# Kernel tuning notes

Measured on AMD Instinct MI355X. Metric: run time of the kernel, lower is better.

Reference implementation:

```python
"""One inference step of a single-layer hybrid decoder: parallel RetNet retention and GLA
branches merged by per-channel sigmoid gates, then a gated ConvFFN channel mixer.

Inputs:
  x_prompt   (BATCH, SEQ, D_MODEL)          new prompt sequences, positions 0..SEQ-1
  x_sample   (DEC_BATCH, DEC_SEQ, D_MODEL)  new tokens at positions PAST_LEN..PAST_LEN+DEC_SEQ-1
  state_ret  (DEPTH, DEC_BATCH, RET_HEADS, RET_DK, RET_DV)  retention recurrent state
  state_gla  (DEPTH, DEC_BATCH, GLA_HEADS, GLA_DK, GLA_DV)  GLA recurrent state
  cache_conv (DEPTH, DEC_BATCH, CONV_WIDTH-1, D_FF)         last up-projected rows of the ConvFFN
  followed by the weights (leading DEPTH axis) and the final norm gain.

Outputs (tuple):
  y_prompt          (BATCH, SEQ, D_MODEL)
  y_sample          (DEC_BATCH, DEC_SEQ, D_MODEL)
  ret_state_prompt  (DEPTH, BATCH, RET_HEADS, RET_DK, RET_DV)
  ret_state_sample  (DEPTH, DEC_BATCH, RET_HEADS, RET_DK, RET_DV)
  gla_state_prompt  (DEPTH, BATCH, GLA_HEADS, GLA_DK, GLA_DV)
  gla_state_sample  (DEPTH, DEC_BATCH, GLA_HEADS, GLA_DK, GLA_DV)
  conv_prompt       (DEPTH, BATCH, CONV_WIDTH-1, D_FF)
  conv_sample       (DEPTH, DEC_BATCH, CONV_WIDTH-1, D_FF)
"""
import jax, jax.numpy as jnp
from jax import lax

D_MODEL = 1024
BATCH = 8
SEQ = 2048
DEPTH = 1
DEC_BATCH = 128
DEC_SEQ = 4
PAST_LEN = 16384

RET_HEADS = 4
RET_DK = 128
RET_DV = 128
GLA_HEADS = 4
GLA_DK = 64
GLA_DV = 128
GLA_GATE_RANK = 16
GLA_GATE_TAU = 16.0
D_FF = 2816
CONV_WIDTH = 3
CHUNK = 64
ROPE_BASE = 10000.0
EPS = 1e-6

SPLIT_SIZES = (RET_HEADS * RET_DK, RET_HEADS * RET_DK, RET_HEADS * RET_DV, RET_HEADS * RET_DV,
               GLA_HEADS * GLA_DK, GLA_HEADS * GLA_DK, GLA_HEADS * GLA_DV, GLA_HEADS * GLA_DV,
               GLA_GATE_RANK, D_MODEL, D_MODEL)
D_IN = (2 * RET_HEADS * RET_DK + 2 * RET_HEADS * RET_DV + 2 * GLA_HEADS * GLA_DK
        + 2 * GLA_HEADS * GLA_DV + GLA_GATE_RANK + 2 * D_MODEL)


def rmsnorm(x, g):
    xf = x.astype(jnp.float32)
    y = xf * lax.rsqrt(jnp.mean(xf * xf, axis=-1, keepdims=True) + EPS)
    return (y * g.astype(jnp.float32)).astype(x.dtype)


def group_rmsnorm(o, g):
    B, L, H, dv = o.shape
    of = o.astype(jnp.float32)
    y = of * lax.rsqrt(jnp.mean(of * of, axis=-1, keepdims=True) + EPS)
    y = y.reshape(B, L, H * dv) * g.astype(jnp.float32)
    return y.astype(o.dtype)


def rotary(t, pos):
    half = t.shape[-1] // 2
    inv = ROPE_BASE ** (-jnp.arange(half, dtype=jnp.float32) / half)
    ang = pos[:, None] * inv[None, :]
    cos = jnp.cos(ang)[None, :, None, :]
    sin = jnp.sin(ang)[None, :, None, :]
    tf = t.astype(jnp.float32)
    t1, t2 = tf[..., :half], tf[..., half:]
    out = jnp.concatenate([t1 * cos - t2 * sin, t1 * sin + t2 * cos], axis=-1)
    return out.astype(t.dtype)


def chunked_gated_linear(q, k, v, log_a, s0):
    '''Per-token causal recurrence S_t = diag(a_t) S_{t-1} + k_t^T v_t, o_t = q_t S_t,
    evaluated in chunks. q,k,log_a: (B,L,H,dk); v: (B,L,H,dv); s0: (B,H,dk,dv).'''
    B, L, H, dk = q.shape
    dv = v.shape[-1]
    C = CHUNK if L % CHUNK == 0 else L
    n = L // C

    def to_chunks(t):
        return t.astype(jnp.float32).reshape(B, n, C, H, t.shape[-1]).transpose(1, 0, 3, 2, 4)

    qc, kc, vc, ac = to_chunks(q), to_chunks(k), to_chunks(v), to_chunks(log_a)
    mask = jnp.tril(jnp.ones((C, C), dtype=bool))

    def step(S, inp):
        qi, ki, vi, ai = inp
        b = jnp.cumsum(ai, axis=2)
        b_last = b[:, :, -1:, :]
        q_dec = qi * jnp.exp(b)
        k_dec = ki * jnp.exp(-b)
        scores = jnp.einsum('bhid,bhjd->bhij', q_dec, k_dec)
        scores = jnp.where(mask, scores, 0.0)
        o = (jnp.einsum('bhij,bhjv->bhiv', scores, vi)
             + jnp.einsum('bhid,bhdv->bhiv', q_dec, S))
        k_tail = ki * jnp.exp(b_last - b)
        S_new = (jnp.exp(b_last[:, :, 0, :])[..., None] * S
                 + jnp.einsum('bhjd,bhjv->bhdv', k_tail, vi))
        return S_new, o

    S, o = lax.scan(step, s0.astype(jnp.float32), (qc, kc, vc, ac))
    o = o.transpose(1, 0, 3, 2, 4).reshape(B, L, H, dv)
    return o.astype(v.dtype), S.astype(s0.dtype)


def causal_dwconv(u, prev, w, b):
    L = u.shape[1]
    ext = jnp.concatenate([prev.astype(u.dtype), u], axis=1)
    out = b + ext[:, 0:L] * w[0]
    for i in range(1, CONV_WIDTH):
        out = out + ext[:, i:i + L] * w[i]
    return out, ext[:, -(CONV_WIDTH - 1):]


def split_cols(p):
    outs, start = [], 0
    for s in SPLIT_SIZES:
        outs.append(p[..., start:start + s])
        start += s
    return outs


def layer(x, pos, s_ret, s_gla, conv_prev, ln1, w_in, w_gate_up, b_gate_up, g_ret, g_gla,
          w_ret_out, w_gla_out, w_o, ln2, w_up, conv_w, conv_b, w_down):
    B, L, _ = x.shape
    n = rmsnorm(x, ln1)
    proj = n @ w_in
    rq, rk, rv, rg, gq, gk, gv, gg, ga, m_r, m_g = split_cols(proj)

    rq = rotary(rq.reshape(B, L, RET_HEADS, RET_DK), pos)
    rk = rotary(rk.reshape(B, L, RET_HEADS, RET_DK), pos) * (RET_DK ** -0.5)
    rv = rv.reshape(B, L, RET_HEADS, RET_DV)
    log_gamma = jnp.log(1.0 - 2.0 ** (-5.0 - jnp.arange(RET_HEADS, dtype=jnp.float32)))
    log_g = jnp.broadcast_to(log_gamma[None, None, :, None], (B, L, RET_HEADS, RET_DK))
    o_r, s_ret_new = chunked_gated_linear(rq, rk, rv, log_g, s_ret)
    y_r = (group_rmsnorm(o_r, g_ret) * jax.nn.silu(rg)) @ w_ret_out

    z = (ga @ w_gate_up + b_gate_up).astype(jnp.float32)
    log_a = (jax.nn.log_sigmoid(z) / GLA_GATE_TAU).reshape(B, L, GLA_HEADS, GLA_DK)
    gq = gq.reshape(B, L, GLA_HEADS, GLA_DK) * (GLA_DK ** -0.5)
    gk = gk.reshape(B, L, GLA_HEADS, GLA_DK)
    gv = gv.reshape(B, L, GLA_HEADS, GLA_DV)
    o_g, s_gla_new = chunked_gated_linear(gq, gk, gv, log_a, s_gla)
    y_g = (group_rmsnorm(o_g, g_gla) * jax.nn.silu(gg)) @ w_gla_out

    mix = jax.nn.sigmoid(m_r) * y_r + jax.nn.sigmoid(m_g) * y_g
    h = x + mix @ w_o

    n2 = rmsnorm(h, ln2)
    up = n2 @ w_up
    u, vv = up[..., :D_FF], up[..., D_FF:]
    uc, conv_tail = causal_dwconv(u, conv_prev, conv_w, conv_b)
    h = h + (jax.nn.gelu(uc, approximate=False) * vv) @ w_down
    return h, s_ret_new, s_gla_new, conv_tail


def setup_inputs(seed: int = 0) -> dict:
    key = jax.random.key(seed)
    ks = jax.random.split(key, 24)
    f32 = jnp.float32

    def nrm(k, shape, scale):
        return jax.random.normal(k, shape, f32) * scale

    def gain(k, shape):
        return 1.0 + 0.02 * jax.random.normal(k, shape, f32)

    return {
        'x_prompt': nrm(ks[0], (BATCH, SEQ, D_MODEL), 1.0),
        'x_sample': nrm(ks[1], (DEC_BATCH, DEC_SEQ, D_MODEL), 1.0),
        'state_ret': nrm(ks[2], (DEPTH, DEC_BATCH, RET_HEADS, RET_DK, RET_DV), 0.3),
        'state_gla': nrm(ks[3], (DEPTH, DEC_BATCH, GLA_HEADS, GLA_DK, GLA_DV), 0.3),
        'cache_conv': nrm(ks[4], (DEPTH, DEC_BATCH, CONV_WIDTH - 1, D_FF), 1.0),
        'ln1': gain(ks[5], (DEPTH, D_MODEL)),
        'w_in': nrm(ks[6], (DEPTH, D_MODEL, D_IN), D_MODEL ** -0.5),
        'w_gate_up': nrm(ks[7], (DEPTH, GLA_GATE_RANK, GLA_HEADS * GLA_DK), GLA_GATE_RANK ** -0.5),
        'b_gate_up': nrm(ks[8], (DEPTH, GLA_HEADS * GLA_DK), 0.1),
        'g_ret': gain(ks[9], (DEPTH, RET_HEADS * RET_DV)),
        'g_gla': gain(ks[10], (DEPTH, GLA_HEADS * GLA_DV)),
        'w_ret_out': nrm(ks[11], (DEPTH, RET_HEADS * RET_DV, D_MODEL), (RET_HEADS * RET_DV) ** -0.5),
        'w_gla_out': nrm(ks[12], (DEPTH, GLA_HEADS * GLA_DV, D_MODEL), (GLA_HEADS * GLA_DV) ** -0.5),
        'w_o': nrm(ks[13], (DEPTH, D_MODEL, D_MODEL), D_MODEL ** -0.5),
        'ln2': gain(ks[14], (DEPTH, D_MODEL)),
        'w_up': nrm(ks[15], (DEPTH, D_MODEL, 2 * D_FF), D_MODEL ** -0.5),
        'conv_w': nrm(ks[16], (DEPTH, CONV_WIDTH, D_FF), CONV_WIDTH ** -0.5),
        'conv_b': nrm(ks[17], (DEPTH, D_FF), 0.02),
        'w_down': nrm(ks[18], (DEPTH, D_FF, D_MODEL), D_FF ** -0.5),
        'ln_f': gain(ks[19], (D_MODEL,)),
    }


def reference(x_prompt, x_sample, state_ret, state_gla, cache_conv, ln1, w_in, w_gate_up,
              b_gate_up, g_ret, g_gla, w_ret_out, w_gla_out, w_o, ln2, w_up, conv_w, conv_b,
              w_down, ln_f):
    Bp, Lp, _ = x_prompt.shape
    Ls = x_sample.shape[1]
    dt = x_prompt.dtype
    pos_p = jnp.arange(Lp, dtype=jnp.float32)
    pos_s = PAST_LEN + jnp.arange(Ls, dtype=jnp.float32)

    hp, hs = x_prompt, x_sample
    rp, rs, gp, gs, cp, cs = [], [], [], [], [], []
    for l in range(DEPTH):
        wl = (ln1[l], w_in[l], w_gate_up[l], b_gate_up[l], g_ret[l], g_gla[l], w_ret_out[l],
              w_gla_out[l], w_o[l], ln2[l], w_up[l], conv_w[l], conv_b[l], w_down[l])
        zr = jnp.zeros((Bp, RET_HEADS, RET_DK, RET_DV), dt)
        zg = jnp.zeros((Bp, GLA_HEADS, GLA_DK, GLA_DV), dt)
        zc = jnp.zeros((Bp, CONV_WIDTH - 1, D_FF), dt)
        hp, sr_p, sg_p, cv_p = layer(hp, pos_p, zr, zg, zc, *wl)
        hs, sr_s, sg_s, cv_s = layer(hs, pos_s, state_ret[l], state_gla[l], cache_conv[l], *wl)
        rp.append(sr_p); rs.append(sr_s)
        gp.append(sg_p); gs.append(sg_s)
        cp.append(cv_p); cs.append(cv_s)

    y_prompt = rmsnorm(hp, ln_f)
    y_sample = rmsnorm(hs, ln_f)
    return (y_prompt, y_sample, jnp.stack(rp), jnp.stack(rs), jnp.stack(gp), jnp.stack(gs),
            jnp.stack(cp), jnp.stack(cs))
```

## Files before the change

kernel.hip:

```cpp
#include <hip/hip_runtime.h>
#include <hip/hip_cooperative_groups.h>
#include <cstdio>
namespace cg = cooperative_groups;

#define LAS __attribute__((address_space(3)))
#define DI __device__ __forceinline__
typedef unsigned short bf16_t;
typedef short bf16x8 __attribute__((ext_vector_type(8)));
typedef short s16x4 __attribute__((ext_vector_type(4)));
typedef float f32x4 __attribute__((ext_vector_type(4)));
typedef float f32x2 __attribute__((ext_vector_type(2)));
typedef float f32x16 __attribute__((ext_vector_type(16)));
typedef unsigned u32x4 __attribute__((ext_vector_type(4)));
typedef unsigned u32x2 __attribute__((ext_vector_type(2)));
typedef __bf16 bf16x2_t __attribute__((ext_vector_type(2)));

constexpr int T_TOK = 16896, TP = 16384, DM = 1024, DIN = 5648, NPROJ = 5632, DFF = 2816, NUP = 5632;
constexpr float EPS = 1e-6f;
constexpr size_t OUT_Y = 0, OUT_RSP = 17301504, OUT_RSS = OUT_RSP + 524288, OUT_GSP = OUT_RSS + 8388608, OUT_GSS = OUT_GSP + 262144,
                 OUT_CP = OUT_GSS + 4194304, OUT_CS = OUT_CP + 45056, OUT_END = OUT_CS + 720896;
constexpr size_t WS_WIN = 0, WS_WMIX = WS_WIN + (size_t)NPROJ * DM * 2, WS_WO = WS_WMIX + (size_t)DM * DM * 2, WS_WUP = WS_WO + (size_t)DM * DM * 2,
                 WS_WDN = WS_WUP + (size_t)NUP * DM * 2, WS_PROJ = WS_WDN + (size_t)DM * DFF * 2;
constexpr size_t SEG512 = (size_t)T_TOK * 512 * 2, SEG256 = (size_t)T_TOK * 256 * 2, SEG1024 = (size_t)T_TOK * 1024 * 2;
constexpr size_t PQ_R = WS_PROJ, PK_R = PQ_R + SEG512, PV_R = PK_R + SEG512, PG_R = PV_R + SEG512, PQ_G = PG_R + SEG512, PK_G = PQ_G + SEG256,
                 PV_G = PK_G + SEG256, PG_G = PV_G + SEG512, PM_R = PG_G + SEG512, PM_G = PM_R + SEG1024, WS_PROJ_END = PM_G + SEG1024;
constexpr size_t WS_MIX = PQ_R;
constexpr size_t WS_PART = WS_PROJ + (size_t)T_TOK * DFF * 2;
static_assert(WS_PART + (size_t)88 * 65536 * 4 <= WS_PROJ_END, "partials");
constexpr size_t WS_ACT = WS_PROJ;
constexpr size_t WS_SH = WS_PROJ_END;
constexpr size_t WS_RSTD1 = WS_SH + SEG1024, WS_SSQ2 = WS_RSTD1 + (size_t)T_TOK * 4, WS_EBL = WS_SSQ2 + (size_t)T_TOK * 4,
                 WS_ROPEC = WS_EBL + (size_t)384 * 256 * 4, WS_ROPES = WS_ROPEC + (size_t)2052 * 64 * 4, WS_BAR = WS_ROPES + (size_t)2052 * 64 * 4, WS_END = WS_BAR + 16384;
static_assert(WS_PROJ_END - WS_PROJ == (size_t)T_TOK * NPROJ * 2, "proj layout");
static_assert(WS_END <= (size_t)256 * 1024 * 1024, "workspace");
constexpr int LDS_BYTES = 131072 + 4096 + 16;

struct Params {
    const float *x_prompt, *x_sample, *state_ret, *state_gla, *cache_conv, *ln1, *w_in, *w_gate_up, *b_gate_up, *g_ret, *g_gla, *w_ret_out, *w_gla_out,
        *w_o, *ln2, *w_up, *conv_w, *conv_b, *w_down, *ln_f;
    float* out; unsigned char* ws;
};

DI unsigned pk2(float lo, float hi) { f32x2 v = {lo, hi}; bf16x2_t b = __builtin_convertvector(v, bf16x2_t); return __builtin_bit_cast(unsigned, b); }
DI float bflo(unsigned w) { return __uint_as_float(w << 16); }
DI float bfhi(unsigned w) { return __uint_as_float(w & 0xffff0000u); }
DI float wave_sum(float v) {
#pragma unroll
    for (int o = 1; o < 64; o <<= 1) v += __shfl_xor(v, o);
    return v;
}
DI float sigmoidf_(float x) { return __builtin_amdgcn_rcpf(1.f + __expf(-x)); }
DI const float* x_row(const Params& p, int tok) { return tok < TP ? p.x_prompt + (size_t)tok * DM : p.x_sample + (size_t)(tok - TP) * DM; }
#define LDS_WAIT() asm volatile("s_waitcnt lgkmcnt(0)" ::: "memory")

#define XB_TMO      128
#define XB_XCNT(j)  (256  + 64 * (j))
#define XB_XSUB(j)  (1280 + 64 * (j))
#define XB_XGEN(j)  (2304 + 64 * (j))
#define XB_TOP      3328
#define XB_TOPGEN   3392
#define XCD_BAR_WORDS 3456
#define XB_SPIN_CAP (1u << 22)
DI unsigned xb_ld(unsigned* p) { return __hip_atomic_load(p, __ATOMIC_RELAXED, __HIP_MEMORY_SCOPE_AGENT); }
DI unsigned xb_add(unsigned* p, unsigned v) { return __hip_atomic_fetch_add(p, v, __ATOMIC_RELAXED, __HIP_MEMORY_SCOPE_AGENT); }
DI unsigned xb_xcc_id() { return (unsigned)__builtin_amdgcn_s_getreg((3 << 11) | 20) & 0xFu; }
#define XB_SPIN(cond, bar) do { unsigned _sp = 0; while (cond) { __builtin_amdgcn_s_sleep(1); \
    if ((++_sp & 255u) == 0u) { if (xb_ld(&(bar)[XB_TMO])) break; if (_sp > XB_SPIN_CAP) { atomicAdd(&(bar)[XB_TMO], 1u); break; } } } } while (0)
struct XcdBarrier { unsigned* bar; unsigned x; volatile LAS unsigned* st; };
DI XcdBarrier xcd_barrier_post(unsigned* bar, volatile LAS unsigned* st) {
    XcdBarrier b; b.bar = bar; b.x = xb_xcc_id(); b.st = st;
    if (threadIdx.x == 0) (void)xb_add(&bar[XB_XCNT(b.x)], 1u);
    return b;
}
DI void xcd_barrier_complete(unsigned* bar, unsigned x, unsigned& nloc, unsigned& nx) {
    const unsigned G = gridDim.x * gridDim.y * gridDim.z;
    unsigned sum, cnt, mine, sp = 0u;
    for (;;) {
        sum = 0u; cnt = 0u; mine = 0u;
#pragma unroll
        for (unsigned j = 0; j < 16; ++j) { const unsigned c = xb_ld(&bar[XB_XCNT(j)]); sum += c; cnt += (c > 0u) ? 1u : 0u; mine = (j == x) ? c : mine; }
        if (sum == G) break;
        __builtin_amdgcn_s_sleep(1);
        if ((++sp & 255u) == 0u) { if (xb_ld(&bar[XB_TMO])) break; if (sp > XB_SPIN_CAP) { atomicAdd(&bar[XB_TMO], 1u); break; } }
    }
    nloc = mine > 0u ? mine : 1u; nx = cnt > 0u ? cnt : 1u;
}
DI void xcd_barrier(const XcdBarrier& b) {
    asm volatile("s_waitcnt vmcnt(0)" ::: "memory");
    __syncthreads();
    if (threadIdx.x == 0) {
        unsigned* bar = b.bar;
        __builtin_amdgcn_s_waitcnt(0);
        unsigned nloc = b.st[0], nx = b.st[1];
        if (nloc == 0u) { xcd_barrier_complete(bar, b.x, nloc, nx); b.st[0] = nloc; b.st[1] = nx; }
        const unsigned old = xb_add(&bar[XB_XSUB(b.x)], 1u);
        const unsigned gen = old / nloc;
        if (old + 1u == (gen + 1u) * nloc) {
            __builtin_amdgcn_fence(__ATOMIC_RELEASE, "agent");
            asm volatile("s_waitcnt vmcnt(0)" ::: "memory");
            const unsigned og = xb_add(&bar[XB_TOP], 1u);
            const unsigned tg = og / nx;
            if (og + 1u == (tg + 1u) * nx) xb_add(&bar[XB_TOPGEN], 1u);
            else XB_SPIN(xb_ld(&bar[XB_TOPGEN]) == tg, bar);
            __builtin_amdgcn_fence(__ATOMIC_ACQUIRE, "agent");
            xb_add(&bar[XB_XGEN(b.x)], 1u);
            asm volatile("s_waitcnt vmcnt(0)" ::: "memory");
        } else {
            XB_SPIN(xb_ld(&bar[XB_XGEN(b.x)]) == gen, bar);
            __builtin_amdgcn_fence(__ATOMIC_ACQUIRE, "agent");
            asm volatile("s_waitcnt vmcnt(0)" ::: "memory");
        }
    }
    __syncthreads();
}

// ... 173 lines not shown
#pragma unroll
                for (int bj = 0; bj < 2; ++bj) {
                    const int lc = lc0 + bj * 128;
                    f32x4 v0 = acc[ai][bj][m][0] * rs, v1 = acc[ai][bj][m][1] * rs;
                    if (seg == 4 || seg == 5) {
                        const f32x4 b0 = *(const f32x4*)(bcum + (size_t)row * 256 + lc), b1 = *(const f32x4*)(bcum + (size_t)row * 256 + lc + 4);
                        if (seg == 4) {
#pragma unroll
                            for (int e = 0; e < 4; ++e) { v0[e] *= 0.125f * __expf(b0[e]); v1[e] *= 0.125f * __expf(b1[e]); }
                        } else {
#pragma unroll
                            for (int e = 0; e < 4; ++e) { v0[e] *= __expf(-b0[e]); v1[e] *= __expf(-b1[e]); }
                        }
                    } else if (seg == 3 || seg == 7) {
#pragma unroll
                        for (int e = 0; e < 4; ++e) { v0[e] = v0[e] * sigmoidf_(v0[e]); v1[e] = v1[e] * sigmoidf_(v1[e]); }
                    } else if (seg >= 8) {
#pragma unroll
                        for (int e = 0; e < 4; ++e) { v0[e] = sigmoidf_(v0[e]); v1[e] = sigmoidf_(v1[e]); }
                    }
                    u32x4 w; w.x = pk2(v0[0], v0[1]); w.y = pk2(v0[2], v0[3]); w.z = pk2(v1[0], v1[1]); w.w = pk2(v1[2], v1[3]);
                    __builtin_nontemporal_store(w, (u32x4*)(base + (size_t)row * ld + lc));
                }
            }
    }
};
struct EpiMix {
    static constexpr bool PERM = true, MIDK = true;
    const bf16_t* mr; const bf16_t* mg; bf16_t* mix;
    DI void mid(AccT& acc, const Unit& u, int wr, int wc, int fr, int fq) const {
        int row0 = u.pm * 256 + wr * 64 + fr, c0 = u.pn * 256 + wc * 32 + 8 * fq;
        asm volatile("" : "+v"(row0), "+v"(c0));
#pragma unroll
        for (int ai = 0; ai < 2; ++ai)
#pragma unroll
            for (int m = 0; m < 4; ++m) {
                const int row = row0 + ai * 128 + m * 16;
#pragma unroll
                for (int bj = 0; bj < 2; ++bj) {
                    const u32x4 a = *(const u32x4*)(mr + (size_t)row * 1024 + c0 + bj * 128), b = *(const u32x4*)(mg + (size_t)row * 1024 + c0 + bj * 128);
                    f32x4 r0, r1;
                    r0[0] = bflo(a.x) * __builtin_amdgcn_rcpf(fmaxf(bflo(b.x), 1e-30f)); r0[1] = bfhi(a.x) * __builtin_amdgcn_rcpf(fmaxf(bfhi(b.x), 1e-30f)); r0[2] = bflo(a.y) * __builtin_amdgcn_rcpf(fmaxf(bflo(b.y), 1e-30f)); r0[3] = bfhi(a.y) * __builtin_amdgcn_rcpf(fmaxf(bfhi(b.y), 1e-30f));
                    r1[0] = bflo(a.z) * __builtin_amdgcn_rcpf(fmaxf(bflo(b.z), 1e-30f)); r1[1] = bfhi(a.z) * __builtin_amdgcn_rcpf(fmaxf(bfhi(b.z), 1e-30f)); r1[2] = bflo(a.w) * __builtin_amdgcn_rcpf(fmaxf(bflo(b.w), 1e-30f)); r1[3] = bfhi(a.w) * __builtin_amdgcn_rcpf(fmaxf(bfhi(b.w), 1e-30f));
                    acc[ai][bj][m][0] *= r0; acc[ai][bj][m][1] *= r1;
                }
                __builtin_amdgcn_sched_barrier(0);
            }
    }
    DI void operator()(const AccT& acc, const Unit& u, int wr, int wc, int fr, int fq) const {
        const int row0 = u.pm * 256 + wr * 64 + fr, c0 = u.pn * 256 + wc * 32 + 8 * fq;
#pragma unroll
        for (int ai = 0; ai < 2; ++ai)
#pragma unroll
            for (int m = 0; m < 4; ++m) {
                const int row = row0 + ai * 128 + m * 16;
#pragma unroll
                for (int bj = 0; bj < 2; ++bj) {
                    const u32x4 b = *(const u32x4*)(mg + (size_t)row * 1024 + c0 + bj * 128);
                    const f32x4 v0 = acc[ai][bj][m][0], v1 = acc[ai][bj][m][1];
                    u32x4 w; w.x = pk2(v0[0] * bflo(b.x), v0[1] * bfhi(b.x)); w.y = pk2(v0[2] * bflo(b.y), v0[3] * bfhi(b.y));
                    w.z = pk2(v1[0] * bflo(b.z), v1[1] * bfhi(b.z)); w.w = pk2(v1[2] * bflo(b.w), v1[3] * bfhi(b.w));
                    *(u32x4*)(mix + (size_t)row * 1024 + c0 + bj * 128) = w;
                }
            }
    }
};
struct EpiH {
    static constexpr bool PERM = true, MIDK = false;
    const float* xp; const float* xs; float* h; bf16_t* hb; float* ssq;
    DI void mid(AccT&, const Unit&, int, int, int, int) const {}
    DI void operator()(const AccT& acc, const Unit& u, int wr, int wc, int fr, int fq) const {
        const int row0 = u.pm * 256 + wr * 64 + fr, c0 = u.pn * 256 + wc * 32 + 8 * fq;
#pragma unroll
        for (int ai = 0; ai < 2; ++ai)
#pragma unroll
            for (int m = 0; m < 4; ++m) {
                const int row = row0 + ai * 128 + m * 16;
                const float* xr = row < TP ? xp + (size_t)row * DM : xs + (size_t)(row - TP) * DM;
                float ss = 0.f;
#pragma unroll
                for (int bj = 0; bj < 2; ++bj) {
                    const int c = c0 + bj * 128;
                    const f32x4 v0 = acc[ai][bj][m][0] + *(const f32x4*)(xr + c), v1 = acc[ai][bj][m][1] + *(const f32x4*)(xr + c + 4);
                    *(f32x4*)(h + (size_t)row * DM + c) = v0; *(f32x4*)(h + (size_t)row * DM + c + 4) = v1;
                    u32x4 w; w.x = pk2(v0[0], v0[1]); w.y = pk2(v0[2], v0[3]); w.z = pk2(v1[0], v1[1]); w.w = pk2(v1[2], v1[3]);
                    *(u32x4*)(hb + (size_t)row * DM + c) = w;
                    ss += v0[0] * v0[0] + v0[1] * v0[1] + v0[2] * v0[2] + v0[3] * v0[3] + v1[0] * v1[0] + v1[1] * v1[1] + v1[2] * v1[2] + v1[3] * v1[3];
                }
                ss += __shfl_xor(ss, 16); ss += __shfl_xor(ss, 32);
                if (fq == 0) unsafeAtomicAdd(ssq + row, ss);
            }
    }
};
DI f32x2 gelu_pk(f32x2 v) {
    const f32x2 av = __builtin_elementwise_abs(v), d = av * 0.2316418882f + 1.0f;
    f32x2 t; t.x = __builtin_amdgcn_rcpf(d.x); t.y = __builtin_amdgcn_rcpf(d.y);
    f32x2 q = t * 0.5307027145f + (-0.7265760135f); q = q * t + 0.7107068705f; q = q * t + (-0.142248368f); q = q * t + 0.127414796f; q = q * t;
    const f32x2 s = (v * v) * (-0.72134752044f);
    f32x2 e; e.x = __builtin_amdgcn_exp2f(s.x); e.y = __builtin_amdgcn_exp2f(s.y);
    const f32x2 m = v * (q * e), r = v - m;
    f32x2 o; o.x = v.x < 0.f ? m.x : r.x; o.y = v.y < 0.f ? m.y : r.y; return o;
}
#define DPPF(old_, src_, ctrl_) __int_as_float(__builtin_amdgcn_update_dpp(__float_as_int(old_), __float_as_int(src_), (ctrl_), 0xf, 0xf, false))
struct EpiUpConv {
    static constexpr bool PERM = true, MIDK = false;
    const float* ssq; bf16_t* act; const float* cw; const float* cb; const float* cache; float* out; LAS float* xch;
    DI void mid(AccT&, const Unit&, int, int, int, int) const {}
    DI void operator()(const AccT& acc, const Unit& u, int wr, int wc, int fr, int fq) const {
        const int tokbase = u.pm * 254 - 2, cl = wc * 32 + 8 * fq, f0 = u.pn * 128 + cl;
        float sq[2][4];
#pragma unroll
        for (int ai = 0; ai < 2; ++ai)
#pragma unroll
            for (int m = 0; m < 4; ++m) { const int tok = tokbase + ai * 128 + wr * 64 + m * 16 + fr; sq[ai][m] = (tok >= 0 && tok < T_TOK) ? ssq[tok] : -1.f; }
        f32x4 cb4[2], w04[2], w14[2], w24[2];
#pragma unroll
        for (int n = 0; n < 2; ++n) { cb4[n] = *(const f32x4*)(cb + f0 + 4 * n); w04[n] = *(const f32x4*)(cw + f0 + 4 * n); w14[n] = *(const f32x4*)(cw + DFF + f0 + 4 * n); w24[n] = *(const f32x4*)(cw + 2 * DFF + f0 + 4 * n); }
        float rs[2][4];
#pragma unroll
        for (int ai = 0; ai < 2; ++ai)
#pragma unroll
            for (int m = 0; m < 4; ++m) rs[ai][m] = sq[ai][m] >= 0.f ? rsqrtf(sq[ai][m] * (1.f / DM) + EPS) : 0.f;
        if (fr >= 14) {
#pragma unroll
            for (int ai = 0; ai < 2; ++ai) { LAS float* xp = xch + ((2 * ai + wr) * 2 + (fr - 14)) * 128 + cl;
                *(LAS f32x4*)xp = acc[ai][0][3][0] * rs[ai][3]; *(LAS f32x4*)(xp + 4) = acc[ai][0][3][1] * rs[ai][3]; }
        }
        asm volatile("s_waitcnt lgkmcnt(0)" ::: "memory"); __builtin_amdgcn_s_barrier(); __builtin_amdgcn_s_barrier(); asm volatile("" ::: "memory");
        const bool samp_tile = (tokbase + 255 >= TP);
#pragma unroll
        for (int ai = 0; ai < 2; ++ai) {
            const int g = 2 * ai + wr;
            f32x4 prev[2];
#pragma unroll
            for (int m = 0; m < 4; ++m) {
                const int i = ai * 128 + wr * 64 + m * 16 + fr, tok = tokbase + i;
                int l; const bool samp = tok >= TP;
                if (!samp) l = tok & 2047; else l = (tok - TP) & 3;
                u32x4 w; f32x4 curs[2];
#pragma unroll
                for (int n = 0; n < 2; ++n) {
                    const f32x4 cur = acc[ai][0][m][n] * rs[ai][m], vv = acc[ai][1][m][n] * rs[ai][m];
                    f32x4 x1, x2;
                    if (m == 0) {
                        f32x4 h1 = {0.f, 0.f, 0.f, 0.f}, h2 = {0.f, 0.f, 0.f, 0.f};
                        if (g >= 1) { h1 = *(const LAS f32x4*)(xch + ((g - 1) * 2 + 1) * 128 + cl + 4 * n); h2 = *(const LAS f32x4*)(xch + ((g - 1) * 2 + (fr == 0 ? 0 : 1)) * 128 + cl + 4 * n); }
#pragma unroll
                        for (int e = 0; e < 4; ++e) { x1[e] = DPPF(h1[e], cur[e], 0x111); x2[e] = DPPF(h2[e], cur[e], 0x112); }
                    } else {
#pragma unroll
                        for (int e = 0; e < 4; ++e) { const float o1 = DPPF(0.f, prev[n][e], 0x121), o2 = DPPF(0.f, prev[n][e], 0x122);
                            x1[e] = DPPF(o1, cur[e], 0x111); x2[e] = DPPF(o2, cur[e], 0x112); }
                    }
                    prev[n] = cur; curs[n] = cur;
                    if (l < 2) {
                        if (samp_tile && samp) {
                            const int bidx = (tok - TP) >> 2;
                            if (tok < T_TOK) { const f32x4 c1 = *(const f32x4*)(cache + ((size_t)bidx * 2 + 1) * DFF + f0 + 4 * n), c0 = *(const f32x4*)(cache + ((size_t)bidx * 2 + l) * DFF + f0 + 4 * n);
                                x2 = c0; if (l == 0) x1 = c1; }
                        } else { x2 = (f32x4){0.f, 0.f, 0.f, 0.f}; if (l == 0) x1 = x2; }
                    }
                    const f32x4 uc = cb4[n] + w04[n] * x2 + w14[n] * x1 + w24[n] * cur;
                    const f32x2 ga = gelu_pk((f32x2){uc[0], uc[1]}), gb = gelu_pk((f32x2){uc[2], uc[3]});
                    const unsigned p0 = pk2(ga.x * vv[0], ga.y * vv[1]), p1 = pk2(gb.x * vv[2], gb.y * vv[3]);
                    if (n == 0) { w.x = p0; w.y = p1; } else { w.z = p0; w.w = p1; }
                }
                if (i >= 2 && tok < T_TOK) {
                    *(u32x4*)(act + (size_t)tok * DFF + f0) = w;
                    if (!samp) { if (l >= 2046) { float* o = out + OUT_CP + ((size_t)(tok >> 11) * 2 + (l - 2046)) * DFF + f0; *(f32x4*)o = curs[0]; *(f32x4*)(o + 4) = curs[1]; } }
                    else if (l >= 2) { float* o = out + OUT_CS + ((size_t)((tok - TP) >> 2) * 2 + (l - 2)) * DFF + f0; *(f32x4*)o = curs[0]; *(f32x4*)(o + 4) = curs[1]; }
                }
            }
        }
    }
};
template <bool DRY> struct EpiDownT {
    static constexpr bool PERM = true, MIDK = false;
    float* h;
    DI void mid(AccT&, const Unit&, int, int, int, int) const {}
    DI void operator()(const AccT& acc, const Unit& u, int wr, int wc, int fr, int fq) const {
        const int row0 = u.pm * 256 + wr * 64 + fr, c0 = u.pn * 256 + wc * 32 + 8 * fq;
#pragma unroll
        for (int ai = 0; ai < 2; ++ai)
#pragma unroll
            for (int m = 0; m < 4; ++m) {
                const int row = row0 + ai * 128 + m * 16;
#pragma unroll
                for (int bj = 0; bj < 2; ++bj) {
                    float* hp = h + (size_t)row * DM + c0 + bj * 128;
                    const f32x4 h0 = *(const f32x4*)hp, h1 = *(const f32x4*)(hp + 4);
                    f32x4 v0 = acc[ai][bj][m][0] + h0, v1 = acc[ai][bj][m][1] + h1;
                    if (DRY && h != nullptr) { v0 = h0; v1 = h1; }
                    *(f32x4*)hp = v0; *(f32x4*)(hp + 4) = v1;
                }
            }
    }
};

struct EpiPart {
    static constexpr bool PERM = true, MIDK = false;
    float* part;
    DI void mid(AccT&, const Unit&, int, int, int, int) const {}
    DI void operator()(const AccT& acc, const Unit& u, int wr, int wc, int fr, int fq) const {
        float* base = part + (size_t)u.id * 65536 + (wr * 64 + fr) * 256 + wc * 32 + 8 * fq;
#pragma unroll
        for (int ai = 0; ai < 2; ++ai)
#pragma unroll
            for (int m = 0; m < 4; ++m)
#pragma unroll
                for (int bj = 0; bj < 2; ++bj) { float* q = base + (ai * 128 + m * 16) * 256 + bj * 128; *(f32x4*)q = acc[ai][bj][m][0]; *(f32x4*)(q + 4) = acc[ai][bj][m][1]; }
    }
};

DI void transpose_item(const float* __restrict__ src, int ldsrc, int srccol, int k0, const float* __restrict__ scale, bf16_t* dst, int lddst, int n0dst, int k0dst,
                       LAS float* scr, int lane) {
    float tv[32];
#pragma unroll
    for (int i = 0; i < 32; ++i) { const int kk = 2 * i + (lane >> 5); tv[i] = src[(size_t)(k0 + kk) * ldsrc + srccol]; }
    if (scale) {
#pragma unroll
        for (int i = 0; i < 32; ++i) tv[i] *= scale[k0 + 2 * i + (lane >> 5)];
    }
#pragma unroll
    for (int i = 0; i < 32; ++i) scr[(2 * i + (lane >> 5)) * 33 + (lane & 31)] = tv[i];
    LDS_WAIT();
    const int c = lane & 7;
#pragma unroll
    for (int j = 0; j < 4; ++j) { const int n = (lane >> 3) + 8 * j; const LAS float* s = scr + (8 * c) * 33 + n;
        u32x4 o; o.x = pk2(s[0 * 33], s[1 * 33]); o.y = pk2(s[2 * 33], s[3 * 33]); o.z = pk2(s[4 * 33], s[5 * 33]); o.w = pk2(s[6 * 33], s[7 * 33]);
        *(u32x4*)(dst + (size_t)(n0dst + n) * lddst + k0dst + 8 * c) = o; }
    LDS_WAIT();
}
DI float log_sigmoid(float z) { return fminf(z, 0.f) - __logf(1.f + __expf(-fabsf(z))); }

DI void phase0(const Params& p, LAS unsigned char* lds) {
    int tid = threadIdx.x; asm volatile("" : "+v"(tid));
    const int lane = tid & 63, wave = tid >> 6;
    unsigned char* ws = p.ws;
    LAS bf16_t* wga = (LAS bf16_t*)lds;
    LAS float* gas = (LAS float*)(lds + 33024);
    LAS float* scr = (LAS float*)(lds + 41216 + wave * 8448);
    bf16_t* xb = (bf16_t*)((unsigned char*)p.out + 0);
    float* rstd1 = (float*)(ws + WS_RSTD1); float* bcum = (float*)(ws + WS_SH); float* ebl = (float*)(ws + WS_EBL);
    { const int gt = blockIdx.x * 512 + tid, ng = gridDim.x * 512;
      float* ssq2 = (float*)(ws + WS_SSQ2);
      for (int i = gt; i < T_TOK; i += ng) ssq2[i] = 0.f;
      float* rc = (float*)(ws + WS_ROPEC); float* rsn = (float*)(ws + WS_ROPES);
      for (int i = gt; i < 2052 * 64; i += ng) { const int pi = i >> 6, fi = i & 63; const double pos = (double)(pi < 2048 ? pi : 16384 + (pi - 2048));
          const double inv = exp(-(double)fi * (9.210340371976184 / 64.0)); const double ang = pos * inv; const double kk = rint(ang * 0.15915494309189535);
          const float r = (float)(ang - kk * 6.283185307179586); rc[i] = cosf(r); rsn[i] = sinf(r); } }
    {
        LAS float* accp = (LAS float*)(lds + 41216);
        LAS float* ssp = accp + 2048;
        LAS float* tot = ssp + 128;
        for (int k = tid; k < DM; k += 512) { const float g = p.ln1[k]; const float* s = p.w_in + (size_t)k * DIN + 3584;
            const f32x4 s0 = *(const f32x4*)s, s1 = *(const f32x4*)(s + 4), s2 = *(const f32x4*)(s + 8), s3 = *(const f32x4*)(s + 12);
            const float sv[16] = {s0[0], s0[1], s0[2], s0[3], s1[0], s1[1], s1[2], s1[3], s2[0], s2[1], s2[2], s2[3], s3[0], s3[1], s3[2], s3[3]};
#pragma unroll
            for (int r = 0; r < 16; r += 2) { const unsigned w = pk2(sv[r] * g, sv[r + 1] * g); wga[r * 1032 + k] = (bf16_t)(w & 0xffffu); wga[(r + 1) * 1032 + k] = (bf16_t)(w >> 16); } }
        __syncthreads();
        for (int u = blockIdx.x; u < 264; u += gridDim.x) {
            const int r16 = lane & 15, kq = lane >> 4, rg = wave & 3, kh = wave >> 2, row = u * 64 + rg * 16 + r16;
            const float* xr = x_row(p, row) + kh * 512;
            bf16_t* xbr = xb + (size_t)row * DM + kh * 512;
            const LAS bf16_t* wgr = wga + r16 * 1032 + kh * 512;
            f32x4 acc = {0.f, 0.f, 0.f, 0.f}; float ss = 0.f;
            for (int ks = 0; ks < 16; ks += 8) {
                f32x4 v[8][2];
#pragma unroll
                for (int q = 0; q < 8; ++q) { v[q][0] = *(const f32x4*)(xr + (ks + q) * 32 + kq * 8); v[q][1] = *(const f32x4*)(xr + (ks + q) * 32 + kq * 8 + 4); }
#pragma unroll
                for (int q = 0; q < 8; ++q) {
                    const f32x4 a0 = v[q][0], a1 = v[q][1];
                    ss += a0[0] * a0[0] + a0[1] * a0[1] + a0[2] * a0[2] + a0[3] * a0[3] + a1[0] * a1[0] + a1[1] * a1[1] + a1[2] * a1[2] + a1[3] * a1[3];
                    u32x4 w; w.x = pk2(a0[0], a0[1]); w.y = pk2(a0[2], a0[3]); w.z = pk2(a1[0], a1[1]); w.w = pk2(a1[2], a1[3]);
                    *(u32x4*)(xbr + (ks + q) * 32 + kq * 8) = w;
                    const bf16x8 bfrag = *(const LAS bf16x8*)(wgr + (ks + q) * 32 + kq * 8);
                    acc = __builtin_amdgcn_mfma_f32_16x16x32_bf16(__builtin_bit_cast(bf16x8, w), bfrag, acc, 0, 0, 0);
                }
            }
            ss += __shfl_xor(ss, 16); ss += __shfl_xor(ss, 32);
// ... 274 lines not shown
    float* sout = p.out + (branch == 0 ? OUT_RSS : OUT_GSS) + (size_t)(b * 4 + head) * DK * 128;
    const int tok0 = TP + 4 * b;
    LAS float* qs = (LAS float*)lds;
    LAS float* ks = qs + 4 * 128;
    LAS float* vs = ks + 4 * 128;
    LAS float* es = vs + 4 * 128;
    LAS float* Ps = es + 128;
    LAS float* ssq = Ps + 16;
    LAS float* op = ssq + 16;
    for (int i = tid; i < 4 * DK; i += 512) { const int t = i / DK, d = i % DK;
        qs[t * DK + d] = __uint_as_float((unsigned)Q[(size_t)(tok0 + t) * (4 * DK) + d] << 16); ks[t * DK + d] = __uint_as_float((unsigned)K[(size_t)(tok0 + t) * (4 * DK) + d] << 16); }
    { const int t = tid >> 7, v = tid & 127; vs[t * 128 + v] = __uint_as_float((unsigned)V[(size_t)(tok0 + t) * 512 + v] << 16); }
    if (tid < DK) {
        if (DK == 128) { const float lg2 = log2f(1.f - exp2f(-5.f - (float)head)); es[tid] = exp2f(4.f * lg2); }
        else es[tid] = ((const float*)(ws + WS_EBL))[(size_t)(256 + b) * 256 + head * 64 + tid];
    }
    __syncthreads();
    if (tid < 16) { const int i = tid >> 2, j = tid & 3; float s = 0.f; if (j <= i) { for (int d = 0; d < DK; ++d) s += qs[i * DK + d] * ks[j * DK + d]; } Ps[tid] = s; }
    {
        const int vq = tid & 31, dg = tid >> 5;
        f32x4 oa[4];
#pragma unroll
        for (int i = 0; i < 4; ++i) oa[i] = (f32x4){0.f, 0.f, 0.f, 0.f};
        f32x4 v4[4];
#pragma unroll
        for (int j = 0; j < 4; ++j) v4[j] = *(const LAS f32x4*)(vs + j * 128 + 4 * vq);
        f32x4 s0[DK / 16];
#pragma unroll
        for (int rr = 0; rr < DK / 16; ++rr) s0[rr] = *(const f32x4*)(sin_ + (size_t)(dg + 16 * rr) * 128 + 4 * vq);
#pragma unroll
        for (int rr = 0; rr < DK / 16; ++rr) {
            const int d = dg + 16 * rr;
            f32x4 sn = s0[rr];
#pragma unroll
            for (int i = 0; i < 4; ++i) { oa[i] += s0[rr] * qs[i * DK + d]; sn += v4[i] * ks[i * DK + d]; }
            sn *= es[d];
            *(f32x4*)(sout + (size_t)d * 128 + 4 * vq) = sn;
        }
#pragma unroll
        for (int i = 0; i < 4; ++i) *(LAS f32x4*)(op + (dg * 4 + i) * 128 + 4 * vq) = oa[i];
    }
    __syncthreads();
    {
        const int i = tid >> 7, v = tid & 127;
        float o = 0.f;
#pragma unroll
        for (int dg = 0; dg < 16; ++dg) o += op[(dg * 4 + i) * 128 + v];
#pragma unroll
        for (int j = 0; j < 4; ++j) o += Ps[i * 4 + j] * vs[j * 128 + v];
        const float s = wave_sum(o * o);
        if ((tid & 63) == 0) ssq[tid >> 6] = s;
        __syncthreads();
        const float rs = rsqrtf((ssq[2 * i] + ssq[2 * i + 1]) * (1.f / 128.f) + EPS);
        const float gate = __uint_as_float((unsigned)G[(size_t)(tok0 + i) * 512 + v] << 16);
        const unsigned wv = pk2(o * rs * gain[v] * gate, 0.f);
        arg[(size_t)(tok0 + i) * 1024 + v] = (bf16_t)(wv & 0xffffu);
    }
    __syncthreads();
}

template <bool FULL> DI void chain_call(const Params& p, LAS unsigned char* lds, int chain, int c0, int nc, int nprev, bool wf) {
    const int branch = chain >> 5, bh = chain & 31;
    if (branch == 0) chain_prompt<128, FULL>(p, lds, 0, bh >> 2, bh & 3, c0, nc, nprev, wf); else chain_prompt<64, FULL>(p, lds, 1, bh >> 2, bh & 3, c0, nc, nprev, wf);
}
DI void sample_call(const Params& p, LAS unsigned char* lds, int u) {
    const int branch = u >> 9, bh = u & 511;
    if (branch == 0) sample_unit<128>(p, lds, 0, bh >> 2, bh & 3); else sample_unit<64>(p, lds, 1, bh >> 2, bh & 3);
}
DI void phase2(const Params& p, LAS unsigned char* lds, const XcdBarrier& xbar) {
    const int G = gridDim.x, bx = blockIdx.x;
    if (G == 256) {
        const int chain = bx & 63, seg = bx >> 6;
        if (seg < 3) chain_call<false>(p, lds, chain, 8 * seg, 8, seg, false);
        else { sample_call(p, lds, bx - 192); sample_call(p, lds, bx - 192 + 64); }
        xcd_barrier(xbar);
        chain_call<true>(p, lds, chain, 8 * seg, 8, seg, seg == 3);
        for (int u = 128 + bx; u < 1024; u += 256) sample_call(p, lds, u);
    } else {
        for (int c = bx; c < 64; c += G) chain_call<true>(p, lds, c, 0, 32, 0, true);
        for (int u = bx; u < 1024; u += G) sample_call(p, lds, u);
    }
}

template <bool DRY> DI void phase_final(const Params& p) {
    const int lane = threadIdx.x & 63, gw = blockIdx.x * 8 + (threadIdx.x >> 6), ngw = gridDim.x * 8;
    for (int row = gw; row < T_TOK; row += ngw) {
        f32x4* hp = (f32x4*)(p.out + (size_t)row * DM) + lane;
        f32x4 v[4]; float s = 0.f;
#pragma unroll
        for (int j = 0; j < 4; ++j) v[j] = hp[64 * j];
        if (row >= TP) {
            const float* part = (const float*)(p.ws + WS_PART) + (size_t)((row - TP) & 255) * 256 + 4 * lane;
#pragma unroll
            for (int j = 0; j < 4; ++j) { const int su = ((row - TP) >> 8) * 4 + j;
                for (int kp = 0; kp < 11; ++kp) v[j] += *(const f32x4*)(part + (size_t)(su * 11 + kp) * 65536); }
        }
#pragma unroll
        for (int j = 0; j < 4; ++j) s += v[j][0] * v[j][0] + v[j][1] * v[j][1] + v[j][2] * v[j][2] + v[j][3] * v[j][3];
        const float rs = rsqrtf(wave_sum(s) * (1.f / DM) + EPS);
#pragma unroll
        for (int j = 0; j < 4; ++j) { const f32x4 g = *((const f32x4*)p.ln_f + lane + 64 * j); f32x4 o = v[j] * rs * g; if (DRY && p.out != nullptr) o = v[j]; hp[64 * j] = o; }
    }
}

__global__ void __launch_bounds__(512, 2) fwd_megakernel(Params p) {
    extern __shared__ __attribute__((aligned(16))) unsigned char shm[];
    LAS unsigned char* lds = (LAS unsigned char*)shm;
    cg::grid_group grid = cg::this_grid();
    if (p.ws == nullptr) grid.sync();
    if (threadIdx.x < 4) ((LAS unsigned*)(lds + 131072 + 4096))[threadIdx.x] = 0u;
    __syncthreads();
    const XcdBarrier xbar = xcd_barrier_post((unsigned*)(p.ws + WS_BAR), (volatile LAS unsigned*)(lds + 131072 + 4096));
    unsigned char* ws = p.ws;
    const int G = gridDim.x, bx = blockIdx.x;
    bf16_t* xb = (bf16_t*)p.out;
    bf16_t* arg = (bf16_t*)((unsigned char*)p.out + SEG1024);

#ifndef PHMASK
#define PHMASK 0x1ff
#endif
#define PH(n) if ((PHMASK >> (n)) & 1)
    PH(0) phase0(p, lds);
    xcd_barrier(xbar);
#if defined(DUP_PH) && DUP_PH == 0
    phase0(p, lds);
    xcd_barrier(xbar);
#endif
    PH(1) {
        pg8::Gemm g{xb, (const bf16_t*)(ws + WS_WIN), T_TOK, NPROJ, DM, DM, DM, 256}; pg8::StaticOrder S; S.init(T_TOK, NPROJ, G, bx);
        EpiProj E{ws, (const float*)(ws + WS_RSTD1), (const float*)(ws + WS_SH), (const float*)(ws + WS_ROPEC), (const float*)(ws + WS_ROPES)};
        pg8::gemm_phase<EpiProj, pg8::StaticOrder, 16>(lds, g, S, E);
#if defined(DUP_PH) && DUP_PH == 1
        xcd_barrier(xbar);
        pg8::gemm_phase<EpiProj, pg8::StaticOrder, 16>(lds, g, S, E);
#endif
    }
    xcd_barrier(xbar);
    PH(2) phase2(p, lds, xbar);
    xcd_barrier(xbar);
#if defined(DUP_PH) && DUP_PH == 2
    phase2(p, lds, xbar);
    xcd_barrier(xbar);
#endif
    PH(3) {
        pg8::Gemm g{arg, (const bf16_t*)(ws + WS_WMIX), T_TOK, DM, DM, DM, DM, 256}; pg8::StaticOrder S; S.init(T_TOK, DM, G, bx);
        EpiMix E{(const bf16_t*)(ws + PM_R), (const bf16_t*)(ws + PM_G), (bf16_t*)(ws + WS_MIX)};
        pg8::gemm_phase<EpiMix, pg8::StaticOrder, 16>(lds, g, S, E);
#if defined(DUP_PH) && DUP_PH == 3
        xcd_barrier(xbar);
        pg8::gemm_phase<EpiMix, pg8::StaticOrder, 16>(lds, g, S, E);
#endif
    }
    xcd_barrier(xbar);
    PH(4) {
        pg8::Gemm g{(const bf16_t*)(ws + WS_MIX), (const bf16_t*)(ws + WS_WO), T_TOK, DM, DM, DM, DM, 256}; pg8::StaticOrder S; S.init(T_TOK, DM, G, bx);
        EpiH E{p.x_prompt, p.x_sample, p.out, (bf16_t*)(ws + WS_SH), (float*)(ws + WS_SSQ2)};
        pg8::gemm_phase<EpiH, pg8::StaticOrder, 16>(lds, g, S, E);
    }
    xcd_barrier(xbar);
    PH(5) {
        pg8::Gemm g{(const bf16_t*)(ws + WS_SH) - 2 * DM, (const bf16_t*)(ws + WS_WUP), T_TOK, NUP, DM, DM, DM, 254}; pg8::StaticOrder S; S.init_tiles(67, 22, G, bx);
        EpiUpConv E{(const float*)(ws + WS_SSQ2), (bf16_t*)(ws + WS_ACT), p.conv_w, p.conv_b, p.cache_conv, p.out, (LAS float*)(lds + 131072)};
        pg8::gemm_phase<EpiUpConv, pg8::StaticOrder, 16>(lds, g, S, E);
#if defined(DUP_PH) && DUP_PH == 5
        xcd_barrier(xbar);
        pg8::gemm_phase<EpiUpConv, pg8::StaticOrder, 16>(lds, g, S, E);
#endif
    }
    xcd_barrier(xbar);
    PH(7) {
        pg8::Gemm g{(const bf16_t*)(ws + WS_ACT), (const bf16_t*)(ws + WS_WDN), T_TOK, DM, DFF, DFF, DFF, 256}; pg8::StaticOrder S; S.init_tiles(64, 4, G, bx);
#if defined(DUP_PH) && DUP_PH == 7
        { EpiDownT<true> E0{p.out}; pg8::gemm_phase<EpiDownT<true>, pg8::StaticOrder, 44>(lds, g, S, E0); xcd_barrier(xbar); }
#endif
        EpiDownT<false> E{p.out};
        pg8::gemm_phase<EpiDownT<false>, pg8::StaticOrder, 44>(lds, g, S, E);
        {
            pg8::PieceOrder S2{G, bx}; EpiPart E2{(float*)(ws + WS_PART)};
            pg8::gemm_phase<EpiPart, pg8::PieceOrder, 4>(lds, g, S2, E2); }
    }
    xcd_barrier(xbar);
#if defined(DUP_PH) && DUP_PH == 8
    phase_final<true>(p);
    xcd_barrier(xbar);
#endif
    PH(8) phase_final<false>(p);
}

extern "C" void kernel_launch(void* const* d_in, const int* in_sizes, int n_in, void* d_out, int out_size, void* d_ws, size_t ws_size, hipStream_t stream) {
    static int grid = 0;
    if (grid == 0) {
        if (n_in != 20 || out_size != (int)OUT_END || ws_size < WS_END) { fprintf(stderr, "kernel_launch: unexpected shapes (n_in %d, out %d, ws %zu)\n", n_in, out_size, ws_size); grid = -1; return; }
        int dev = 0, cus = 0, per_cu = 0;
        hipGetDevice(&dev);
        hipDeviceGetAttribute(&cus, hipDeviceAttributeMultiprocessorCount, dev);
        if (hipFuncSetAttribute((const void*)fwd_megakernel, hipFuncAttributeMaxDynamicSharedMemorySize, LDS_BYTES) != hipSuccess) { fprintf(stderr, "kernel_launch: hipFuncSetAttribute failed\n"); grid = -1; return; }
        hipOccupancyMaxActiveBlocksPerMultiprocessor(&per_cu, (const void*)fwd_megakernel, 512, LDS_BYTES);
        if (per_cu < 1) { fprintf(stderr, "kernel_launch: occupancy query gave %d\n", per_cu); per_cu = 1; }
        grid = cus * 1;
        (void)hipGetLastError();
    }
    if (grid < 0) return;
    Params p{};
    const float** f = (const float**)&p;
    for (int i = 0; i < 20; ++i) f[i] = (const float*)d_in[i];
    p.out = (float*)d_out; p.ws = (unsigned char*)d_ws;
    if (hipMemsetAsync((unsigned char*)d_ws + WS_BAR, 0, 16384, stream) != hipSuccess) { fprintf(stderr, "kernel_launch: memset failed\n"); return; }
    void* args[] = {&p};
    hipError_t e = hipLaunchCooperativeKernel((const void*)fwd_megakernel, dim3(grid), dim3(512), args, LDS_BYTES, stream);
    if (e != hipSuccess) fprintf(stderr, "cooperative launch failed: %s (grid %d)\n", hipGetErrorString(e), grid);
}
```

Measured before the change: 986.6 us.

## Fuse final RMSNorm into down-projection epilogue via cross-block row-sum exchange

```diff
diff --git a/kernel.hip b/kernel.hip
--- a/kernel.hip
+++ b/kernel.hip
@@ -30,7 +30,8 @@
 constexpr size_t WS_ACT = WS_PROJ;
 constexpr size_t WS_SH = WS_PROJ_END;
 constexpr size_t WS_RSTD1 = WS_SH + SEG1024, WS_SSQ2 = WS_RSTD1 + (size_t)T_TOK * 4, WS_EBL = WS_SSQ2 + (size_t)T_TOK * 4,
-                 WS_ROPEC = WS_EBL + (size_t)384 * 256 * 4, WS_ROPES = WS_ROPEC + (size_t)2052 * 64 * 4, WS_BAR = WS_ROPES + (size_t)2052 * 64 * 4, WS_END = WS_BAR + 16384;
+                 WS_ROPEC = WS_EBL + (size_t)384 * 256 * 4, WS_ROPES = WS_ROPEC + (size_t)2052 * 64 * 4, WS_BAR = WS_ROPES + (size_t)2052 * 64 * 4, WS_CNT = WS_BAR + 16384  ,
+                 WS_EXCH = WS_CNT + 8192  , WS_END = WS_EXCH + (size_t)TP * 16;
 static_assert(WS_PROJ_END - WS_PROJ == (size_t)T_TOK * NPROJ * 2, "proj layout");
 static_assert(WS_END <= (size_t)256 * 1024 * 1024, "workspace");
 constexpr int LDS_BYTES = 131072 + 4096 + 16;
@@ -370,7 +371,6 @@
                 for (int bj = 0; bj < 2; ++bj) {
                     const int c = c0 + bj * 128;
                     const f32x4 v0 = acc[ai][bj][m][0] + *(const f32x4*)(xr + c), v1 = acc[ai][bj][m][1] + *(const f32x4*)(xr + c + 4);
-                    *(f32x4*)(h + (size_t)row * DM + c) = v0; *(f32x4*)(h + (size_t)row * DM + c + 4) = v1;
                     u32x4 w; w.x = pk2(v0[0], v0[1]); w.y = pk2(v0[2], v0[3]); w.z = pk2(v1[0], v1[1]); w.w = pk2(v1[2], v1[3]);
                     *(u32x4*)(hb + (size_t)row * DM + c) = w;
                     ss += v0[0] * v0[0] + v0[1] * v0[1] + v0[2] * v0[2] + v0[3] * v0[3] + v1[0] * v1[0] + v1[1] * v1[1] + v1[2] * v1[2] + v1[3] * v1[3];
@@ -462,29 +462,66 @@
         }
     }
 };
-template <bool DRY> struct EpiDownT {
+struct EpiDownNorm {
     static constexpr bool PERM = true, MIDK = false;
-    float* h;
+    const bf16_t* hb; float* y; const float* lnf; float* exch; unsigned* cnt; LAS float* xl;
     DI void mid(AccT&, const Unit&, int, int, int, int) const {}
-    DI void operator()(const AccT& acc, const Unit& u, int wr, int wc, int fr, int fq) const {
-        const int row0 = u.pm * 256 + wr * 64 + fr, c0 = u.pn * 256 + wc * 32 + 8 * fq;
+    DI void operator()(const AccT& acc_, const Unit& u, int wr, int wc, int fr, int fq) const {
+        AccT& acc = const_cast<AccT&>(acc_);
+        const int lrow0 = wr * 64 + fr, row0 = u.pm * 256 + lrow0, c0 = u.pn * 256 + wc * 32 + 8 * fq;
 #pragma unroll
         for (int ai = 0; ai < 2; ++ai)
 #pragma unroll
             for (int m = 0; m < 4; ++m) {
                 const int row = row0 + ai * 128 + m * 16;
+                float ss = 0.f;
 #pragma unroll
                 for (int bj = 0; bj < 2; ++bj) {
-                    float* hp = h + (size_t)row * DM + c0 + bj * 128;
-                    const f32x4 h0 = *(const f32x4*)hp, h1 = *(const f32x4*)(hp + 4);
-                    f32x4 v0 = acc[ai][bj][m][0] + h0, v1 = acc[ai][bj][m][1] + h1;
-                    if (DRY && h != nullptr) { v0 = h0; v1 = h1; }
-                    *(f32x4*)hp = v0; *(f32x4*)(hp + 4) = v1;
+                    const u32x4 hv = *(const u32x4*)(hb + (size_t)row * DM + c0 + bj * 128);
+                    f32x4 v0 = acc[ai][bj][m][0], v1 = acc[ai][bj][m][1];
+                    v0[0] += bflo(hv.x); v0[1] += bfhi(hv.x); v0[2] += bflo(hv.y); v0[3] += bfhi(hv.y); v1[0] += bflo(hv.z); v1[1] += bfhi(hv.z); v1[2] += bflo(hv.w); v1[3] += bfhi(hv.w);
+                    acc[ai][bj][m][0] = v0; acc[ai][bj][m][1] = v1;
+                    ss += v0[0] * v0[0] + v0[1] * v0[1] + v0[2] * v0[2] + v0[3] * v0[3] + v1[0] * v1[0] + v1[1] * v1[1] + v1[2] * v1[2] + v1[3] * v1[3];
+                }
+                ss += __shfl_xor(ss, 16); ss += __shfl_xor(ss, 32);
+                if (fq == 0) xl[(lrow0 + ai * 128 + m * 16) * 4 + wc] = ss;
+            }
+        unsigned* pc = cnt + u.pm * 32;
+#define G5_PUBLISH() do { if (wc == 0) { \
+            if (fq == 0) { \
+                _Pragma("unroll") for (int ai = 0; ai < 2; ++ai) _Pragma("unroll") for (int m = 0; m < 4; ++m) { const int lr = lrow0 + ai * 128 + m * 16; const f32x4 q = *(const LAS f32x4*)(xl + lr * 4); \
+                    __hip_atomic_store(exch + (size_t)(u.pm * 256 + lr) * 4 + u.pn, (q[0] + q[1]) + (q[2] + q[3]), __ATOMIC_RELAXED, __HIP_MEMORY_SCOPE_AGENT); } } \
+            asm volatile("s_waitcnt vmcnt(0)" ::: "memory"); \
+            __builtin_amdgcn_fence(__ATOMIC_RELEASE, "agent"); \
+            asm volatile("s_waitcnt vmcnt(0)" ::: "memory"); \
+            if (fr == 0 && fq == 0) __hip_atomic_fetch_add(pc, 1u, __ATOMIC_RELAXED, __HIP_MEMORY_SCOPE_AGENT); } } while (0)
+        asm volatile("s_waitcnt lgkmcnt(0)" ::: "memory"); __builtin_amdgcn_s_barrier(); asm volatile("" ::: "memory");
+        if (wr == 1) G5_PUBLISH();
+        asm volatile("s_waitcnt lgkmcnt(0)" ::: "memory"); __builtin_amdgcn_s_barrier(); asm volatile("" ::: "memory");
+        if (wr == 0) G5_PUBLISH();
+#undef G5_PUBLISH
+        {
+            unsigned spins = 0;
+            while (__hip_atomic_load(pc, __ATOMIC_RELAXED, __HIP_MEMORY_SCOPE_AGENT) < 8u && ++spins < (1u << 18)) __builtin_amdgcn_s_sleep(16);
+            __builtin_amdgcn_fence(__ATOMIC_ACQUIRE, "agent"); }
+#pragma unroll
+        for (int ai = 0; ai < 2; ++ai)
+#pragma unroll
+            for (int m = 0; m < 4; ++m) {
+                const int row = row0 + ai * 128 + m * 16;
+                f32x4 q;
+                q[0] = __hip_atomic_load(exch + (size_t)row * 4 + 0, __ATOMIC_RELAXED, __HIP_MEMORY_SCOPE_AGENT); q[1] = __hip_atomic_load(exch + (size_t)row * 4 + 1, __ATOMIC_RELAXED, __HIP_MEMORY_SCOPE_AGENT);
+                q[2] = __hip_atomic_load(exch + (size_t)row * 4 + 2, __ATOMIC_RELAXED, __HIP_MEMORY_SCOPE_AGENT); q[3] = __hip_atomic_load(exch + (size_t)row * 4 + 3, __ATOMIC_RELAXED, __HIP_MEMORY_SCOPE_AGENT);
+                const float rs = rsqrtf(((q[0] + q[1]) + (q[2] + q[3])) * (1.f / DM) + EPS);
+#pragma unroll
+                for (int bj = 0; bj < 2; ++bj) {
+                    const int c = c0 + bj * 128;
+                    const f32x4 g0 = *(const f32x4*)(lnf + c), g1 = *(const f32x4*)(lnf + c + 4);
+                    *(f32x4*)(y + (size_t)row * DM + c) = acc[ai][bj][m][0] * rs * g0; *(f32x4*)(y + (size_t)row * DM + c + 4) = acc[ai][bj][m][1] * rs * g1;
                 }
             }
     }
 };
-
 struct EpiPart {
     static constexpr bool PERM = true, MIDK = false;
     float* part;
@@ -925,24 +962,23 @@
     }
 }
 
-template <bool DRY> DI void phase_final(const Params& p) {
+DI void phase_final(const Params& p) {
     const int lane = threadIdx.x & 63, gw = blockIdx.x * 8 + (threadIdx.x >> 6), ngw = gridDim.x * 8;
-    for (int row = gw; row < T_TOK; row += ngw) {
-        f32x4* hp = (f32x4*)(p.out + (size_t)row * DM) + lane;
+    const bf16_t* hb = (const bf16_t*)(p.ws + WS_SH);
+    for (int row = TP + gw; row < T_TOK; row += ngw) {
         f32x4 v[4]; float s = 0.f;
-#pragma unroll
-        for (int j = 0; j < 4; ++j) v[j] = hp[64 * j];
-        if (row >= TP) {
-            const float* part = (const float*)(p.ws + WS_PART) + (size_t)((row - TP) & 255) * 256 + 4 * lane;
-#pragma unroll
-            for (int j = 0; j < 4; ++j) { const int su = ((row - TP) >> 8) * 4 + j;
-                for (int kp = 0; kp < 11; ++kp) v[j] += *(const f32x4*)(part + (size_t)(su * 11 + kp) * 65536); }
-        }
-#pragma unroll
-        for (int j = 0; j < 4; ++j) s += v[j][0] * v[j][0] + v[j][1] * v[j][1] + v[j][2] * v[j][2] + v[j][3] * v[j][3];
+        const float* part = (const float*)(p.ws + WS_PART) + (size_t)((row - TP) & 255) * 256 + 4 * lane;
+#pragma unroll
+        for (int j = 0; j < 4; ++j) {
+            const u32x2 hv = *(const u32x2*)(hb + (size_t)row * DM + 256 * j + 4 * lane);
+            v[j] = (f32x4){bflo(hv.x), bfhi(hv.x), bflo(hv.y), bfhi(hv.y)};
+            const int su = ((row - TP) >> 8) * 4 + j;
+            for (int kp = 0; kp < 11; ++kp) v[j] += *(const f32x4*)(part + (size_t)(su * 11 + kp) * 65536);
+            s += v[j][0] * v[j][0] + v[j][1] * v[j][1] + v[j][2] * v[j][2] + v[j][3] * v[j][3];
+        }
         const float rs = rsqrtf(wave_sum(s) * (1.f / DM) + EPS);
 #pragma unroll
-        for (int j = 0; j < 4; ++j) { const f32x4 g = *((const f32x4*)p.ln_f + lane + 64 * j); f32x4 o = v[j] * rs * g; if (DRY && p.out != nullptr) o = v[j]; hp[64 * j] = o; }
+        for (int j = 0; j < 4; ++j) { const f32x4 g = *(const f32x4*)(p.ln_f + 256 * j + 4 * lane); *(f32x4*)(p.out + (size_t)row * DM + 256 * j + 4 * lane) = v[j] * rs * g; }
     }
 }
 
@@ -1013,21 +1049,13 @@
     xcd_barrier(xbar);
     PH(7) {
         pg8::Gemm g{(const bf16_t*)(ws + WS_ACT), (const bf16_t*)(ws + WS_WDN), T_TOK, DM, DFF, DFF, DFF, 256}; pg8::StaticOrder S; S.init_tiles(64, 4, G, bx);
-#if defined(DUP_PH) && DUP_PH == 7
-        { EpiDownT<true> E0{p.out}; pg8::gemm_phase<EpiDownT<true>, pg8::StaticOrder, 44>(lds, g, S, E0); xcd_barrier(xbar); }
-#endif
-        EpiDownT<false> E{p.out};
-        pg8::gemm_phase<EpiDownT<false>, pg8::StaticOrder, 44>(lds, g, S, E);
-        {
-            pg8::PieceOrder S2{G, bx}; EpiPart E2{(float*)(ws + WS_PART)};
+        EpiDownNorm E{(const bf16_t*)(ws + WS_SH), p.out, p.ln_f, (float*)(ws + WS_EXCH), (unsigned*)(ws + WS_CNT), (LAS float*)(lds + 131072)};
+        pg8::gemm_phase<EpiDownNorm, pg8::StaticOrder, 44>(lds, g, S, E);
+        {   pg8::PieceOrder S2{G, bx}; EpiPart E2{(float*)(ws + WS_PART)};
             pg8::gemm_phase<EpiPart, pg8::PieceOrder, 4>(lds, g, S2, E2); }
     }
     xcd_barrier(xbar);
-#if defined(DUP_PH) && DUP_PH == 8
-    phase_final<true>(p);
-    xcd_barrier(xbar);
-#endif
-    PH(8) phase_final<false>(p);
+    PH(8) phase_final(p);
 }
 
 extern "C" void kernel_launch(void* const* d_in, const int* in_sizes, int n_in, void* d_out, int out_size, void* d_ws, size_t ws_size, hipStream_t stream) {
@@ -1048,7 +1076,7 @@
     const float** f = (const float**)&p;
     for (int i = 0; i < 20; ++i) f[i] = (const float*)d_in[i];
     p.out = (float*)d_out; p.ws = (unsigned char*)d_ws;
-    if (hipMemsetAsync((unsigned char*)d_ws + WS_BAR, 0, 16384, stream) != hipSuccess) { fprintf(stderr, "kernel_launch: memset failed\n"); return; }
+    if (hipMemsetAsync((unsigned char*)d_ws + WS_BAR, 0, 16384 + 8192, stream) != hipSuccess) { fprintf(stderr, "kernel_launch: memset failed\n"); return; }
     void* args[] = {&p};
     hipError_t e = hipLaunchCooperativeKernel((const void*)fwd_megakernel, dim3(grid), dim3(512), args, LDS_BYTES, stream);
     if (e != hipSuccess) fprintf(stderr, "cooperative launch failed: %s (grid %d)\n", hipGetErrorString(e), grid);
```

Result: faster. 963.7 us (-2.3%).
